# Kernel optimization log

Measured on AMD Instinct MI355X. Metric: run time of the kernel, lower is better.

The kernel has to match this reference:

```python
"""Hybrid bidirectional encoder block (DEPTH layers, post-norm DeepNorm).

Each layer:
  proj = x @ w_in                       one combined input projection, columns split into
                                         [q (8x64) | k (2x64) | v (2x64) | u (512) | v_g (512)]
  attn = windowed GQA (|t-s| <= 128) with ALiBi bias and per-head sink logit, banded 128-blocks
  sgu  = chunked spatial gating: u * (W_s LN(v_g) + b) per 128-position chunk, 8 channel groups
  mix  = concat(RMSNorm(attn), RMSNorm(sgu)) @ w_out
  x    = LN1(alpha * x + mix)
  x    = LN2(alpha * x + relu(x @ w_ff1)^2 @ w_ff2)
Input x: (BATCH, SEQ, D_MODEL) float32. Output: (BATCH, SEQ, D_MODEL).
"""
import jax, jax.numpy as jnp
from jax import lax

D_MODEL = 1024
BATCH = 8
SEQ = 8192
DEPTH = 1

HEAD_DIM = 64
ATTN_WIDTH = D_MODEL // 2
N_Q_HEADS = ATTN_WIDTH // HEAD_DIM
N_KV_HEADS = max(1, N_Q_HEADS // 4)
Q_PER_KV = N_Q_HEADS // N_KV_HEADS
KV_WIDTH = N_KV_HEADS * HEAD_DIM
WINDOW = 128
BLOCK = 128
GMLP_WIDTH = D_MODEL - ATTN_WIDTH
GMLP_GROUPS = GMLP_WIDTH // HEAD_DIM
GMLP_GROUP_DIM = GMLP_WIDTH // GMLP_GROUPS
CHUNK = 128
MIX_WIDTH = ATTN_WIDTH + GMLP_WIDTH
D_FF = 4 * D_MODEL
IN_WIDTH = ATTN_WIDTH + 2 * KV_WIDTH + 2 * GMLP_WIDTH
SPLITS = [ATTN_WIDTH, ATTN_WIDTH + KV_WIDTH, ATTN_WIDTH + 2 * KV_WIDTH,
          ATTN_WIDTH + 2 * KV_WIDTH + GMLP_WIDTH]
ALPHA = (2.0 * DEPTH) ** 0.25
BETA = (8.0 * DEPTH) ** -0.25
LN_EPS = 1e-5
NEG_INF = -1e30


def layer_norm(x, g, b):
    xf = x.astype(jnp.float32)
    mu = jnp.mean(xf, axis=-1, keepdims=True)
    var = jnp.mean(jnp.square(xf - mu), axis=-1, keepdims=True)
    return ((xf - mu) * lax.rsqrt(var + LN_EPS) * g.astype(jnp.float32)
            + b.astype(jnp.float32)).astype(x.dtype)


def rms_norm(x, g):
    xf = x.astype(jnp.float32)
    ms = jnp.mean(jnp.square(xf), axis=-1, keepdims=True)
    return (xf * lax.rsqrt(ms + LN_EPS) * g.astype(jnp.float32)).astype(x.dtype)


def alibi_slopes():
    i = jnp.arange(1, N_Q_HEADS + 1, dtype=jnp.float32)
    return jnp.exp2(-8.0 * i / N_Q_HEADS)


def banded_window_attention(q, k, v, sink):
    B, S = q.shape[0], q.shape[1]
    nb = S // BLOCK
    qb = q.reshape(B, nb, BLOCK, N_KV_HEADS, Q_PER_KV, HEAD_DIM)
    pad = ((0, 0), (BLOCK, BLOCK), (0, 0))
    kp = jnp.pad(k, pad).reshape(B, nb + 2, BLOCK, N_KV_HEADS, HEAD_DIM)
    vp = jnp.pad(v, pad).reshape(B, nb + 2, BLOCK, N_KV_HEADS, HEAD_DIM)
    kb = jnp.concatenate([kp[:, :-2], kp[:, 1:-1], kp[:, 2:]], axis=2)
    vb = jnp.concatenate([vp[:, :-2], vp[:, 1:-1], vp[:, 2:]], axis=2)
    s = jnp.einsum('bnqgrd,bnkgd->bngrqk', qb, kb,
                   preferred_element_type=jnp.float32) * (HEAD_DIM ** -0.5)
    blk = jnp.arange(nb, dtype=jnp.int32)[:, None] * BLOCK
    q_pos = blk + jnp.arange(BLOCK, dtype=jnp.int32)[None, :]
    k_pos = blk - BLOCK + jnp.arange(3 * BLOCK, dtype=jnp.int32)[None, :]
    dist = jnp.abs(q_pos[:, :, None] - k_pos[:, None, :])
    valid = (dist <= WINDOW) & (k_pos[:, None, :] >= 0) & (k_pos[:, None, :] < S)
    slopes = alibi_slopes().reshape(N_KV_HEADS, Q_PER_KV)
    bias = -slopes[None, :, :, None, None] * dist[:, None, None].astype(jnp.float32)
    s = jnp.where(valid[:, None, None], s + bias, NEG_INF)
    sink_b = sink.astype(jnp.float32).reshape(1, 1, N_KV_HEADS, Q_PER_KV, 1, 1)
    m = jnp.maximum(jnp.max(s, axis=-1, keepdims=True), sink_b)
    e = jnp.exp(s - m)
    p = e / (jnp.sum(e, axis=-1, keepdims=True) + jnp.exp(sink_b - m))
    o = jnp.einsum('bngrqk,bnkgd->bnqgrd', p.astype(vb.dtype), vb)
    return o.reshape(B, S, ATTN_WIDTH)


def chunked_spatial_gating(u, vg, ln_g, ln_b, w_s, b_s):
    B, S = u.shape[0], u.shape[1]
    nc = S // CHUNK
    vn = layer_norm(vg, ln_g, ln_b).reshape(B, nc, CHUNK, GMLP_GROUPS, GMLP_GROUP_DIM)
    mixed = jnp.einsum('gts,bnsgc->bntgc', w_s, vn) + b_s.T[None, None, :, :, None]
    return u * mixed.reshape(B, S, GMLP_WIDTH)


def setup_inputs(seed: int = 0) -> dict:
    key = jax.random.key(seed)
    ks = jax.random.split(key, 16)
    f32 = jnp.float32
    L = DEPTH
    x = jax.random.normal(ks[0], (BATCH, SEQ, D_MODEL), f32)
    w_in = jax.random.normal(ks[1], (L, D_MODEL, IN_WIDTH), f32) * D_MODEL ** -0.5
    w_in = w_in.at[:, :, SPLITS[1]:SPLITS[2]].multiply(BETA)
    sink = 0.5 * jax.random.normal(ks[2], (L, N_Q_HEADS), f32)
    gmlp_ln_g = 1.0 + 0.05 * jax.random.normal(ks[3], (L, GMLP_WIDTH), f32)
    gmlp_ln_b = 0.02 * jax.random.normal(ks[4], (L, GMLP_WIDTH), f32)
    w_spatial = jax.random.normal(ks[5], (L, GMLP_GROUPS, CHUNK, CHUNK), f32) * CHUNK ** -0.5
    b_spatial = 1.0 + 0.1 * jax.random.normal(ks[6], (L, GMLP_GROUPS, CHUNK), f32)
    attn_norm_g = 1.0 + 0.05 * jax.random.normal(ks[7], (L, ATTN_WIDTH), f32)
    gmlp_norm_g = 1.0 + 0.05 * jax.random.normal(ks[8], (L, GMLP_WIDTH), f32)
    w_out = jax.random.normal(ks[9], (L, MIX_WIDTH, D_MODEL), f32) * (MIX_WIDTH ** -0.5 * BETA)
    ln1_g = 1.0 + 0.05 * jax.random.normal(ks[10], (L, D_MODEL), f32)
    ln1_b = 0.02 * jax.random.normal(ks[11], (L, D_MODEL), f32)
    w_ff1 = jax.random.normal(ks[12], (L, D_MODEL, D_FF), f32) * (D_MODEL ** -0.5 * BETA)
    w_ff2 = jax.random.normal(ks[13], (L, D_FF, D_MODEL), f32) * (D_FF ** -0.5 * BETA)
    ln2_g = 1.0 + 0.05 * jax.random.normal(ks[14], (L, D_MODEL), f32)
    ln2_b = 0.02 * jax.random.normal(ks[15], (L, D_MODEL), f32)
    return {"x": x, "w_in": w_in, "sink": sink, "gmlp_ln_g": gmlp_ln_g,
            "gmlp_ln_b": gmlp_ln_b, "w_spatial": w_spatial, "b_spatial": b_spatial,
            "attn_norm_g": attn_norm_g, "gmlp_norm_g": gmlp_norm_g, "w_out": w_out,
            "ln1_g": ln1_g, "ln1_b": ln1_b, "w_ff1": w_ff1, "w_ff2": w_ff2,
            "ln2_g": ln2_g, "ln2_b": ln2_b}


def reference(x, w_in, sink, gmlp_ln_g, gmlp_ln_b, w_spatial, b_spatial,
              attn_norm_g, gmlp_norm_g, w_out, ln1_g, ln1_b, w_ff1, w_ff2,
              ln2_g, ln2_b):
    for l in range(DEPTH):
        proj = jnp.einsum('bsd,de->bse', x, w_in[l])
        q, k, v, gu, gv = jnp.split(proj, SPLITS, axis=-1)
        attn = banded_window_attention(q, k, v, sink[l])
        gu = jax.nn.gelu(gu, approximate=False)
        gv = jax.nn.gelu(gv, approximate=False)
        sgu = chunked_spatial_gating(gu, gv, gmlp_ln_g[l], gmlp_ln_b[l],
                                     w_spatial[l], b_spatial[l])
        mixed = jnp.concatenate([rms_norm(attn, attn_norm_g[l]),
                                 rms_norm(sgu, gmlp_norm_g[l])], axis=-1)
        mix_out = jnp.einsum('bse,ed->bsd', mixed, w_out[l])
        x = layer_norm(ALPHA * x + mix_out, ln1_g[l], ln1_b[l])
        h = jnp.square(jax.nn.relu(jnp.einsum('bsd,df->bsf', x, w_ff1[l])))
        ff_out = jnp.einsum('bsf,fd->bsd', h, w_ff2[l])
        x = layer_norm(ALPHA * x + ff_out, ln2_g[l], ln2_b[l])
    return x
```

## Files before the change

kernel.hip:

```cpp
#include <hip/hip_runtime.h>
#include <hip/hip_cooperative_groups.h>
#include <cstdio>
#include <cstdint>
namespace cg = cooperative_groups;
#define MK_N_LAUNCHES 1
namespace pg8 {
#define PG8_LAS __attribute__((address_space(3)))
typedef unsigned short bf16_t;
typedef short bf16x8 __attribute__((ext_vector_type(8)));
typedef float f32x4 __attribute__((ext_vector_type(4)));
typedef unsigned u32x4 __attribute__((ext_vector_type(4)));
constexpr int BM = 256, BK = 64, HALF = 128, HTB = HALF * BK * 2  , STAGE_BYTES = 8 * HTB, NXCD = 8, WGM = 8;

__host__ __device__ __forceinline__ int lds_byte(int r, int c) { const int st = (r >> 4) * 2 + (c >> 5), rr = r & 15, cc = c & 31, ob = rr * 64 + cc * 2; return st * 1024 + (ob ^ (((ob >> 9) & 1) << 5)); }
__host__ __device__ __forceinline__ void stage_rc(int b, int& R, int& C) { const int st = b / 1024, sb = b % 1024, swz = sb ^ (((sb >> 9) & 1) << 5); R = (st >> 1) * 16 + swz / 64; C = (st & 1) * 32 + (swz % 64) / 2; }
__host__ __device__ __forceinline__ int perm32(int rho) { const int n = rho >> 4, i = rho & 15; return 8 * (i >> 2) + 4 * n + (i & 3); }

struct Unit { int pm, pn; };
struct Gemm { const bf16_t* A; const bf16_t* Bt; int M, N, K; };

struct StaticOrder {
    int nM, nN, nwg, G, c;
    __host__ __device__ void init(int M, int N, int G_, int c_) { nM = M / BM; nN = N / BM; nwg = nM * nN; G = G_; c = c_; }
    __host__ __device__ bool next(int i, Unit& u) const {
// ... 119 lines not shown
        const char* nA = has_next ? (const char*)g.A + (size_t)nxt.pm * tstep : cA; const char* nB = has_next ? (const char*)g.Bt + (size_t)nxt.pn * tstep : cB;
        for (int t = 0; t < nt; t += 2) {
            const bool last = (t == nt - 2);
            const char* a1 = cA + (size_t)(t + 1) * kstep;
            const char* a2 = last ? nA : cA + (size_t)(t + 2) * kstep; const char* b2 = last ? nB : cB + (size_t)(t + 2) * kstep;
            const char* a3 = a2 + kstep; const char* b3 = b2 + kstep;
            if (last && has_next) S.a_ready(nxt);
            if constexpr (SP2) {
            PG8_LDB(B0, 0, 0); PG8_LDB(B1, 0, 1); PG8_SCHED; PG8_LDA(At, 0, 0); PG8_STAGE(PG8_SA(1, 1), a1 + hstep, voffA);
            PG8_WAIT_V(8); PG8_WAIT_L(0); PG8_BAR; PG8_MMA(0, 0, At, B0); PG8_MMA(0, 1, At, B1); PG8_BAR; PG8_SCHED;
            PG8_LDA(At, 0, 1); PG8_STAGE(PG8_SB(0, 0), b2, voffB); PG8_STAGE(PG8_SB(0, 1), b2 + hstep, voffB); PG8_STAGE(PG8_SA(0, 0), a2, voffA);
            PG8_WAIT_V(8); PG8_WAIT_L(0); PG8_BAR; PG8_MMA(1, 0, At, B0); PG8_MMA(1, 1, At, B1); PG8_BAR; PG8_SCHED;
            PG8_LDB(B0, 1, 0); PG8_LDB(B1, 1, 1); PG8_SCHED; PG8_LDA(At, 1, 0); PG8_STAGE(PG8_SA(0, 1), a2 + hstep, voffA);
            PG8_WAIT_V(8); PG8_WAIT_L(0); PG8_BAR; PG8_MMA(0, 0, At, B0); PG8_MMA(0, 1, At, B1); PG8_BAR; PG8_SCHED;
            PG8_LDA(At, 1, 1); PG8_STAGE(PG8_SB(1, 0), b3, voffB); PG8_STAGE(PG8_SB(1, 1), b3 + hstep, voffB); PG8_STAGE(PG8_SA(1, 0), a3, voffA);
            PG8_WAIT_V(8); PG8_WAIT_L(0); PG8_BAR; PG8_MMA(1, 0, At, B0); PG8_MMA(1, 1, At, B1); PG8_BAR; PG8_SCHED;
            } else {
            PG8_LDB(B0, 0, 0); PG8_SCHED; PG8_LDA(At, 0, 0); PG8_STAGE(PG8_SA(1, 1), a1 + hstep, voffA);
            PG8_WAIT_L(8); PG8_BAR; PG8_WAIT_L(0); PG8_MMA(0, 0, At, B0); PG8_BAR; PG8_SCHED;
            PG8_LDB(B1, 0, 1); PG8_STAGE(PG8_SB(0, 0), b2, voffB);
            PG8_BAR; PG8_WAIT_L(0); PG8_MMA(0, 1, At, B1); PG8_BAR;
            PG8_LDA(At, 0, 1); PG8_STAGE(PG8_SA(0, 0), a2, voffA);
            PG8_BAR; PG8_WAIT_L(0); PG8_MMA(1, 0, At, B0); PG8_BAR; PG8_SCHED;
            PG8_STAGE(PG8_SB(0, 1), b2 + hstep, voffB);
            PG8_WAIT_V(6); PG8_BAR; PG8_MMA(1, 1, At, B1); PG8_BAR;
            PG8_LDB(B0, 1, 0); PG8_SCHED; PG8_LDA(At, 1, 0); PG8_STAGE(PG8_SA(0, 1), a2 + hstep, voffA);
            PG8_WAIT_L(8); PG8_BAR; PG8_WAIT_L(0); PG8_MMA(0, 0, At, B0); PG8_BAR; PG8_SCHED;
            PG8_LDB(B1, 1, 1); PG8_STAGE(PG8_SB(1, 0), b3, voffB);
            PG8_BAR; PG8_WAIT_L(0); PG8_MMA(0, 1, At, B1); PG8_BAR;
            PG8_LDA(At, 1, 1); PG8_STAGE(PG8_SA(1, 0), a3, voffA);
            PG8_BAR; PG8_WAIT_L(0); PG8_MMA(1, 0, At, B0); PG8_BAR; PG8_SCHED;
            PG8_STAGE(PG8_SB(1, 1), b3 + hstep, voffB);
            PG8_WAIT_V(6); PG8_BAR; PG8_MMA(1, 1, At, B1); PG8_BAR;
            }
        }
        if constexpr (ALIGN_EPI) { if (wr == 0) PG8_BAR; }
        if constexpr (!Epi::AFTER_DRAIN) { E(acc, cur, wr, wc, fr, fq); S.done(cur); }
        if (!has_next) break;
#pragma unroll
        for (int a = 0; a < 2; ++a)
#pragma unroll
            for (int b = 0; b < 2; ++b)
#pragma unroll
                for (int m = 0; m < 4; ++m)
#pragma unroll
                    for (int n = 0; n < 2; ++n) acc[a][b][m][n] = (f32x4){0.f, 0.f, 0.f, 0.f};
        cur = nxt; cA = nA; cB = nB; ++ui;
        if constexpr (ALIGN_EPI) { if (wr == 1) PG8_BAR; }
    }
    PG8_WAIT_V(0);
    if constexpr (!ALIGN_EPI) { if (wr == 0) PG8_BAR; }
    PG8_BAR;
    if constexpr (Epi::AFTER_DRAIN) { E.fused(acc, cur, wr, wc, fr, fq, lds, wid, lane); S.done(cur); }
#undef PG8_SA
#undef PG8_SB
#undef PG8_STAGE
#undef PG8_LDA
#undef PG8_LDB
#undef PG8_MMA
#undef PG8_WAIT_V
#undef PG8_WAIT_L
#undef PG8_BAR
#undef PG8_SCHED
}
}

constexpr int BATCH = 8, SEQ = 8192, DM = 1024, MROWS = BATCH * SEQ, NIN = 1792, FF = 4096;
constexpr int COL_K = 512, COL_V = 640, COL_U = 768, COL_VG = 1280;
constexpr float ALPHA = 1.18920711500272f;
constexpr float LN_EPS = 1e-5f, LOG2E = 1.4426950408889634f, QSCALE = 0.125f * LOG2E;
constexpr int NWAVES = 8, NTHREADS = NWAVES * 64;
constexpr int LDS_BYTES = 147456;
#ifndef MK_N_LAUNCHES
#define MK_N_LAUNCHES 1
#endif
constexpr int N_PHASES = 8;

constexpr size_t MiB = 1u << 20;
constexpr size_t WS_WIN = 2 * MiB, WS_WOUT = 6 * MiB, WS_WF1 = 8 * MiB, WS_WF2 = 16 * MiB, WS_WSP = 24 * MiB;
constexpr size_t WS_X1 = 32 * MiB;
constexpr size_t WS_XB = 160 * MiB;
constexpr size_t WS_PROJ = 288 * MiB;
constexpr size_t WS_MIX = 512 * MiB;
constexpr size_t WS_H = 512 * MiB;
constexpr size_t WS_END = 1024 * MiB;

typedef unsigned short bf16_t;
typedef short bf16x8 __attribute__((ext_vector_type(8)));
typedef short s16x4 __attribute__((ext_vector_type(4)));
typedef float f32x4 __attribute__((ext_vector_type(4)));
typedef float f32x16 __attribute__((ext_vector_type(16)));
typedef unsigned u32x4 __attribute__((ext_vector_type(4)));
typedef unsigned u32x2 __attribute__((ext_vector_type(2)));
#define LAS __attribute__((address_space(3)))
using pg8::cvtpk;
__device__ __forceinline__ float bflo(unsigned w) { return __uint_as_float(w << 16); }
__device__ __forceinline__ float bfhi(unsigned w) { return __uint_as_float(w & 0xffff0000u); }
__device__ __forceinline__ float wave_sum(float v) {
#pragma unroll
    for (int o = 1; o < 64; o <<= 1) v += __shfl_xor(v, o);
    return v;
}

__device__ __forceinline__ void p0_transpose_item(const float* W, int K, int N, bf16_t* WT, LAS float* scr, int item, int lane) {
    const int nblk = N / 32, kb = item / nblk, nb = item % nblk, k0 = 64 * kb, n0 = 32 * nb;
#pragma unroll 8
    for (int i = 0; i < 32; ++i) { const int kk = 2 * i + (lane >> 5); scr[kk * 33 + (lane & 31)] = W[(size_t)(k0 + kk) * N + n0 + (lane & 31)]; }
    asm volatile("s_waitcnt lgkmcnt(0)" ::: "memory");
    const int c = lane & 7;
#pragma unroll
    for (int j = 0; j < 4; ++j) { const int n = (lane >> 3) + 8 * j; const LAS float* s = scr + (8 * c) * 33 + n;
        u32x4 o; o.x = cvtpk(s[0 * 33], s[1 * 33]); o.y = cvtpk(s[2 * 33], s[3 * 33]); o.z = cvtpk(s[4 * 33], s[5 * 33]); o.w = cvtpk(s[6 * 33], s[7 * 33]);
        *(u32x4*)(WT + (size_t)(n0 + n) * K + k0 + 8 * c) = o; }
    asm volatile("s_waitcnt lgkmcnt(0)" ::: "memory");
}
__device__ __forceinline__ void row_to_bf16(const float* xrow, bf16_t* orow, int lane) {
    const f32x4* xr = (const f32x4*)xrow + lane; u32x2* o8 = (u32x2*)orow + lane;
    f32x4 v[4];
#pragma unroll
    for (int j = 0; j < 4; ++j) v[j] = xr[64 * j];
#pragma unroll
    for (int j = 0; j < 4; ++j) { u32x2 w; w.x = cvtpk(v[j].x, v[j].y); w.y = cvtpk(v[j].z, v[j].w); o8[64 * j] = w; }
}
__device__ __forceinline__ void ln_row(const float* xrow, const f32x4 (&g)[4], const f32x4 (&b)[4], bf16_t* oh, float* of, int lane) {
    const f32x4* xr = (const f32x4*)xrow + lane;
    f32x4 v[4]; float s = 0.f;
#pragma unroll
    for (int j = 0; j < 4; ++j) { v[j] = xr[64 * j]; s += (v[j].x + v[j].y) + (v[j].z + v[j].w); }
    const float mean = wave_sum(s) * (1.f / DM); float s2 = 0.f;
#pragma unroll
    for (int j = 0; j < 4; ++j) { v[j] = v[j] - mean; s2 += (v[j].x * v[j].x + v[j].y * v[j].y) + (v[j].z * v[j].z + v[j].w * v[j].w); }
    const float rstd = 1.f / sqrtf(wave_sum(s2) * (1.f / DM) + LN_EPS);
#pragma unroll
    for (int j = 0; j < 4; ++j) { const f32x4 o = v[j] * rstd * g[j] + b[j];
        if (oh) { u32x2 w; w.x = cvtpk(o.x, o.y); w.y = cvtpk(o.z, o.w); ((u32x2*)oh + lane)[64 * j] = w; }
        else ((f32x4*)of + lane)[64 * j] = o; }
}

namespace mix {
constexpr int KS = 144, VS = 192;
constexpr int OFF_K = 0, OFF_V = 384 * KS;
constexpr int VNS = 1088;
constexpr int OFF_SSQA = 128 * VNS;
constexpr int OFF_SSQ8 = OFF_SSQA + 1024;
static_assert(OFF_V + 384 * VS <= OFF_SSQA && OFF_SSQ8 + 4096 <= LDS_BYTES, "P2 LDS map");

__device__ __forceinline__ bf16x8 tr_frag(const LAS unsigned char* p0, const LAS unsigned char* p1) {
    const s16x4 lo = __builtin_bit_cast(s16x4, __builtin_amdgcn_ds_read_tr16_b64_v4i16((LAS s16x4*)p0));
    const s16x4 hi = __builtin_bit_cast(s16x4, __builtin_amdgcn_ds_read_tr16_b64_v4i16((LAS s16x4*)p1));
    return (bf16x8){lo[0], lo[1], lo[2], lo[3], hi[0], hi[1], hi[2], hi[3]};
}
#define MFMA32(a, b, c) __builtin_amdgcn_mfma_f32_32x32x16_bf16((a), (b), (c), 0, 0, 0)

__device__ __forceinline__ void attn_unit(LAS unsigned char* lds, const bf16_t* __restrict__ proj, bf16_t* __restrict__ mixed, const float* __restrict__ sink, const float* __restrict__ ga, int b, int n) {
    const int tid = threadIdx.x, lane = tid & 63, r32 = lane & 31, h = lane >> 5, wid = __builtin_amdgcn_readfirstlane(tid >> 6), qs = wid & 3, hp = wid >> 2;
    const size_t row0 = (size_t)b * SEQ + (size_t)n * 128;
    const int qrel = 32 * qs + r32;
    const bf16_t* qrow = proj + (row0 + qrel) * NIN;
    const int grp = lane >> 4, i16 = lane & 15, qq = i16 >> 2, pp = i16 & 3;
    const int vlane = (4 * h + qq) * VS + (16 * (grp & 1) + 4 * pp) * 2;
    const int klane = r32 * KS + h * 16;
    unsigned held[4][16]; float ssq = 0.f;
#pragma unroll
    for (int g = 0; g < 2; ++g) {
        __syncthreads();
#pragma unroll
        for (int i = 0; i < 6; ++i) { const int c = tid + NTHREADS * i, j = c >> 3, ch = c & 7, kpos = n * 128 - 128 + j;
            u32x4 kv = {0u, 0u, 0u, 0u}, vv = {0u, 0u, 0u, 0u};
            if (kpos >= 0 && kpos < SEQ) { const bf16_t* src = proj + ((size_t)b * SEQ + kpos) * NIN + COL_K + g * 64 + ch * 8; kv = *(const u32x4*)src; vv = *(const u32x4*)(src + (COL_V - COL_K)); }
            *(LAS u32x4*)(lds + OFF_K + j * KS + ch * 16) = kv; *(LAS u32x4*)(lds + OFF_V + j * VS + ch * 16) = vv; }
        __syncthreads();
#pragma unroll
        for (int hh = 0; hh < 2; ++hh) {
            const int head = 4 * g + 2 * hp + hh;
            bf16x8 qr[4];
#pragma unroll
            for (int d0 = 0; d0 < 4; ++d0) qr[d0] = *(const bf16x8*)(qrow + head * 64 + d0 * 16 + h * 8);
            float m = sink[head] * LOG2E, l = (h == 0) ? 1.f : 0.f;
            f32x16 o0 = {}, o1 = {};
            const float slope2 = __builtin_amdgcn_exp2f(-(float)(head + 1)) * LOG2E;
            for (int kt = 0; kt < 9; ++kt) {
                const int j0 = 32 * (qs + kt);
                f32x16 p = {};
                const LAS unsigned char* kp = lds + OFF_K + j0 * KS + klane;
#pragma unroll
                for (int d0 = 0; d0 < 4; ++d0) { const bf16x8 kf = *(const LAS bf16x8*)(kp + d0 * 32); p = MFMA32(kf, qr[d0], p); }
                float tm = -1e30f;
#pragma unroll
                for (int r = 0; r < 16; ++r) { const int krel = j0 + (r & 3) + 8 * (r >> 2) + 4 * h - 128; const int dd = qrel - krel, dist = dd < 0 ? -dd : dd; const int kabs = n * 128 + krel;
                    const bool valid = (dist <= 128) && (kabs >= 0) && (kabs < SEQ);
                    const float s = valid ? p[r] - slope2 * (float)dist : -1e30f; p[r] = s; tm = fmaxf(tm, s); }
                tm = fmaxf(tm, __shfl_xor(tm, 32));
                const float mn = fmaxf(m, tm), f = __builtin_amdgcn_exp2f(m - mn); m = mn; l *= f;
#pragma unroll
                for (int r = 0; r < 16; ++r) { o0[r] *= f; o1[r] *= f; }
                float ls = 0.f;
#pragma unroll
                for (int r = 0; r < 16; ++r) { p[r] = __builtin_amdgcn_exp2f(p[r] - m); ls += p[r]; }
                l += ls;
                u32x4 w0, w1;
                w0.x = cvtpk(p[0], p[1]); w0.y = cvtpk(p[2], p[3]); w0.z = cvtpk(p[4], p[5]); w0.w = cvtpk(p[6], p[7]);
                w1.x = cvtpk(p[8], p[9]); w1.y = cvtpk(p[10], p[11]); w1.z = cvtpk(p[12], p[13]); w1.w = cvtpk(p[14], p[15]);
                const bf16x8 pb0 = __builtin_bit_cast(bf16x8, w0), pb1 = __builtin_bit_cast(bf16x8, w1);
                const LAS unsigned char* vp = lds + OFF_V + j0 * VS + vlane;
                o0 = MFMA32(tr_frag(vp, vp + 8 * VS), pb0, o0);
                o1 = MFMA32(tr_frag(vp + 64, vp + 8 * VS + 64), pb0, o1);
                o0 = MFMA32(tr_frag(vp + 16 * VS, vp + 24 * VS), pb1, o0);
                o1 = MFMA32(tr_frag(vp + 16 * VS + 64, vp + 24 * VS + 64), pb1, o1);
            }
            l += __shfl_xor(l, 32);
            const float inv = 1.f / l;
#pragma unroll
            for (int r = 0; r < 16; ++r) { o0[r] *= inv; o1[r] *= inv; ssq += o0[r] * o0[r] + o1[r] * o1[r]; }
#pragma unroll
            for (int r = 0; r < 8; ++r) { held[g * 2 + hh][r] = cvtpk(o0[2 * r], o0[2 * r + 1]); held[g * 2 + hh][8 + r] = cvtpk(o1[2 * r], o1[2 * r + 1]); }
        }
    }
    ssq += __shfl_xor(ssq, 32);
    LAS float* ssqA = (LAS float*)(lds + OFF_SSQA);
    if (h == 0) ssqA[hp * 128 + qrel] = ssq;
    __syncthreads();
    const float tot = ssqA[qrel] + ssqA[128 + qrel]; const float rstd = 1.f / sqrtf(tot * (1.f / 512.f) + LN_EPS);
    bf16_t* orow = mixed + (row0 + qrel) * DM;
#pragma unroll
    for (int x = 0; x < 4; ++x) { const int head = 4 * (x >> 1) + 2 * hp + (x & 1);
#pragma unroll
        for (int db = 0; db < 2; ++db)
#pragma unroll
            for (int rq = 0; rq < 4; ++rq) { const int d = head * 64 + 32 * db + 8 * rq + 4 * h; const f32x4 g4 = *(const f32x4*)(ga + d);
                const unsigned wa = held[x][db * 8 + 2 * rq], wb = held[x][db * 8 + 2 * rq + 1];
                u32x2 w; w.x = cvtpk(bflo(wa) * rstd * g4.x, bfhi(wa) * rstd * g4.y); w.y = cvtpk(bflo(wb) * rstd * g4.z, bfhi(wb) * rstd * g4.w);
                *(u32x2*)(orow + d) = w; } }
}

template <bool STORE>
__device__ __forceinline__ void sgu_pass(LAS unsigned char* lds, const bf16_t* __restrict__ proj, bf16_t* __restrict__ mixed, const bf16_t* __restrict__ wsb, const float* __restrict__ bsp, const float* __restrict__ gn, size_t row0) {
    const int tid = threadIdx.x, lane = tid & 63, r32 = lane & 31, h = lane >> 5, g = __builtin_amdgcn_readfirstlane(tid >> 6);
    const int grp = lane >> 4, i16 = lane & 15, qq = i16 >> 2, pp = i16 & 3;
    const int vnlane = (8 * h + qq) * VNS + (64 * g + 16 * (grp & 1) + 4 * pp) * 2;
    LAS float* ssq8 = (LAS float*)(lds + OFF_SSQ8);
    for (int tb = 0; tb < 4; ++tb) {
        const int t = 32 * tb + r32;
        f32x16 a0 = {}, a1 = {};
        const bf16_t* wrow = wsb + (size_t)(g * 128 + t) * 128 + 8 * h;
#pragma unroll
        for (int ks = 0; ks < 8; ++ks) { const bf16x8 wf = *(const bf16x8*)(wrow + 16 * ks); const LAS unsigned char* vp = lds + ks * 16 * VNS + vnlane;
            a0 = MFMA32(tr_frag(vp, vp + 4 * VNS), wf, a0); a1 = MFMA32(tr_frag(vp + 64, vp + 4 * VNS + 64), wf, a1); }
        const float bs = bsp[g * 128 + t];
        const bf16_t* gurow = proj + (row0 + t) * NIN + COL_U + 64 * g;
        float rstd = 0.f;
        if (STORE) { float tot = 0.f;
#pragma unroll
            for (int gg = 0; gg < 8; ++gg) tot += ssq8[gg * 128 + t];
            rstd = 1.f / sqrtf(tot * (1.f / 512.f) + LN_EPS); }
        float ss = 0.f;
#pragma unroll
        for (int db = 0; db < 2; ++db)
#pragma unroll
            for (int rq = 0; rq < 4; ++rq) { const int c = 32 * db + 8 * rq + 4 * h; const u32x2 w = *(const u32x2*)(gurow + c);
                const f32x16& a = db ? a1 : a0;
                const float v0 = bflo(w.x) * (a[4 * rq + 0] + bs), v1 = bfhi(w.x) * (a[4 * rq + 1] + bs), v2 = bflo(w.y) * (a[4 * rq + 2] + bs), v3 = bfhi(w.y) * (a[4 * rq + 3] + bs);
                if (STORE) { const f32x4 g4 = *(const f32x4*)(gn + 64 * g + c); u32x2 o; o.x = cvtpk(v0 * rstd * g4.x, v1 * rstd * g4.y); o.y = cvtpk(v2 * rstd * g4.z, v3 * rstd * g4.w);
                    *(u32x2*)(mixed + (row0 + t) * DM + 512 + 64 * g + c) = o; }
                else ss += (v0 * v0 + v1 * v1) + (v2 * v2 + v3 * v3); }
        if (!STORE) { ss += __shfl_xor(ss, 32); if (h == 0) ssq8[g * 128 + t] = ss; }
    }
}
__device__ __forceinline__ void sgu_unit(LAS unsigned char* lds, const bf16_t* __restrict__ proj, bf16_t* __restrict__ mixed, const float* __restrict__ lng, const float* __restrict__ lnb,
                                         const bf16_t* __restrict__ wsb, const float* __restrict__ bsp, const float* __restrict__ gn, int b, int n) {
    const int tid = threadIdx.x, lane = tid & 63, wid = __builtin_amdgcn_readfirstlane(tid >> 6);
    const size_t row0 = (size_t)b * SEQ + (size_t)n * 128;
    __syncthreads();
    { const f32x4 ga = *(const f32x4*)(lng + lane * 8), gb = *(const f32x4*)(lng + lane * 8 + 4), ba = *(const f32x4*)(lnb + lane * 8), bb = *(const f32x4*)(lnb + lane * 8 + 4);
      for (int i = 0; i < 16; ++i) { const int t = wid * 16 + i; const u32x4 w = *(const u32x4*)(proj + (row0 + t) * NIN + COL_VG + lane * 8);
        float v[8] = {bflo(w.x), bfhi(w.x), bflo(w.y), bfhi(w.y), bflo(w.z), bfhi(w.z), bflo(w.w), bfhi(w.w)};
        float s = 0.f;
#pragma unroll
        for (int k = 0; k < 8; ++k) s += v[k];
        const float mean = wave_sum(s) * (1.f / 512.f); float s2 = 0.f;
#pragma unroll
        for (int k = 0; k < 8; ++k) { v[k] -= mean; s2 += v[k] * v[k]; }
        const float rstd = 1.f / sqrtf(wave_sum(s2) * (1.f / 512.f) + LN_EPS);
        u32x4 o; o.x = cvtpk(v[0] * rstd * ga.x + ba.x, v[1] * rstd * ga.y + ba.y); o.y = cvtpk(v[2] * rstd * ga.z + ba.z, v[3] * rstd * ga.w + ba.w);
        o.z = cvtpk(v[4] * rstd * gb.x + bb.x, v[5] * rstd * gb.y + bb.y); o.w = cvtpk(v[6] * rstd * gb.z + bb.z, v[7] * rstd * gb.w + bb.w);
        *(LAS u32x4*)(lds + t * VNS + lane * 16) = o; } }
    __syncthreads();
    sgu_pass<false>(lds, proj, mixed, wsb, bsp, gn, row0);
    __syncthreads();
    sgu_pass<true>(lds, proj, mixed, wsb, bsp, gn, row0);
}
}

struct Args { const float* in[16]; float* out; unsigned char* ws; int ph_lo, ph_hi; };
__global__ void __launch_bounds__(NTHREADS, 2) fwd_kernel(Args args) {
    extern __shared__ __attribute__((aligned(16))) unsigned char lds_raw[];
    LAS unsigned char* lds = (LAS unsigned char*)lds_raw;
    cg::grid_group grid = cg::this_grid();
    const int tid = threadIdx.x, lane = tid & 63, wave = __builtin_amdgcn_readfirstlane(tid >> 6);
    const int G = gridDim.x, bx = blockIdx.x;
    const int vcu = (G % 8 == 0) ? (bx % 8) * (G / 8) + bx / 8 : bx;
    const int gw = vcu * NWAVES + wave, NGW = G * NWAVES;
    unsigned char* ws = args.ws;
    const float* x = args.in[0]; const float* w_in = args.in[1]; const float* sink = args.in[2]; const float* lng = args.in[3]; const float* lnb = args.in[4];
    const float* w_sp = args.in[5]; const float* b_sp = args.in[6]; const float* ga = args.in[7]; const float* gn = args.in[8]; const float* w_out = args.in[9];
    const float* ln1g = args.in[10]; const float* ln1b = args.in[11]; const float* w_f1 = args.in[12]; const float* w_f2 = args.in[13]; const float* ln2g = args.in[14]; const float* ln2b = args.in[15];
    bf16_t* WIN = (bf16_t*)(ws + WS_WIN); bf16_t* WOUT = (bf16_t*)(ws + WS_WOUT); bf16_t* WF1 = (bf16_t*)(ws + WS_WF1); bf16_t* WF2 = (bf16_t*)(ws + WS_WF2); bf16_t* WSP = (bf16_t*)(ws + WS_WSP);
    bf16_t* X1 = (bf16_t*)(ws + WS_X1); bf16_t* XB = (bf16_t*)(ws + WS_XB); bf16_t* PROJ = (bf16_t*)(ws + WS_PROJ); bf16_t* MIX = (bf16_t*)(ws + WS_MIX); bf16_t* HB = (bf16_t*)(ws + WS_H);
    float* out = args.out;
    const int lo = args.ph_lo, hi = args.ph_hi;
#define IN(k) (lo <= (k) && (k) < hi)
#define SEAM(k) do { if (IN(k) && IN((k) + 1)) grid.sync(); } while (0)

    if (IN(0)) {
        LAS float* scr = (LAS float*)(lds + wave * 16384);
        constexpr int I_IN = (DM / 64) * (NIN / 32), I_OUT = (DM / 64) * (DM / 32), I_F1 = (DM / 64) * (FF / 32), I_F2 = (FF / 64) * (DM / 32), I_SP = 8 * 128 * 128 / 512;
        constexpr int NITEMS = I_IN + I_OUT + I_F1 + I_F2 + I_SP;
        for (int it = gw; it < NITEMS; it += NGW) {
            int r = it;
            if (r < I_IN) { p0_transpose_item(w_in, DM, NIN, WIN, scr, r, lane); continue; } r -= I_IN;
            if (r < I_OUT) { p0_transpose_item(w_out, DM, DM, WOUT, scr, r, lane); continue; } r -= I_OUT;
            if (r < I_F1) { p0_transpose_item(w_f1, DM, FF, WF1, scr, r, lane); continue; } r -= I_F1;
            if (r < I_F2) { p0_transpose_item(w_f2, FF, DM, WF2, scr, r, lane); continue; } r -= I_F2;
            { const size_t e = (size_t)r * 512 + lane * 8; const f32x4 a = *(const f32x4*)(w_sp + e), b = *(const f32x4*)(w_sp + e + 4);
              u32x4 o; o.x = cvtpk(a.x, a.y); o.y = cvtpk(a.z, a.w); o.z = cvtpk(b.x, b.y); o.w = cvtpk(b.z, b.w); *(u32x4*)(WSP + e) = o; }
        }
        for (int m = gw; m < MROWS; m += NGW) row_to_bf16(x + (size_t)m * DM, XB + (size_t)m * DM, lane);
    }
    SEAM(0);
    if (IN(1)) {
        pg8::Gemm g{XB, WIN, MROWS, NIN, DM}; pg8::StaticOrder S; S.init(MROWS, NIN, G, bx);
        pg8::EpiAct E{PROJ, NIN, 0, QSCALE};
        pg8::gemm_phase<pg8::EpiAct, pg8::StaticOrder, true, true>(lds, g, S, E);
    }
    SEAM(1);
    if (IN(2)) {
        constexpr int NU = BATCH * (SEQ / 128);
        const int per = (NU + G - 1) / G;
        for (int i = 0; i < per; ++i) { const int u = vcu * per + i; if (u >= NU) break;
            const int b = u / (SEQ / 128), n = u % (SEQ / 128);
            mix::attn_unit(lds, PROJ, MIX, sink, ga, b, n);
            mix::sgu_unit(lds, PROJ, MIX, lng, lnb, WSP, b_sp, gn, b, n); }
    }
    SEAM(2);
    if (IN(3)) {
        pg8::Gemm g{MIX, WOUT, MROWS, DM, DM}; pg8::StaticOrder S; S.init(MROWS, DM, G, bx);
        pg8::EpiRes E{x, nullptr, out, DM, ALPHA};
        pg8::gemm_phase<pg8::EpiRes, pg8::StaticOrder, true, true>(lds, g, S, E);
    }
    SEAM(3);
    if (IN(4)) {
        f32x4 g4[4], b4[4];
#pragma unroll
        for (int j = 0; j < 4; ++j) { g4[j] = ((const f32x4*)ln1g + lane)[64 * j]; b4[j] = ((const f32x4*)ln1b + lane)[64 * j]; }
        for (int m = gw; m < MROWS; m += NGW) ln_row(out + (size_t)m * DM, g4, b4, X1 + (size_t)m * DM, nullptr, lane);
    }
    SEAM(4);
    if (IN(5)) {
        pg8::Gemm g{X1, WF1, MROWS, FF, DM}; pg8::StaticOrder S; S.init(MROWS, FF, G, bx);
        pg8::EpiAct E{HB, FF, 1, 1.f};
        pg8::gemm_phase<pg8::EpiAct, pg8::StaticOrder, true, true>(lds, g, S, E);
    }
    SEAM(5);
    if (IN(6)) {
        pg8::Gemm g{HB, WF2, MROWS, DM, FF}; pg8::StaticOrder S; S.init(MROWS, DM, G, bx);
        pg8::EpiRes E{nullptr, X1, out, DM, ALPHA};
        pg8::gemm_phase<pg8::EpiRes, pg8::StaticOrder, true, true>(lds, g, S, E);
    }
    SEAM(6);
    if (IN(7)) {
        f32x4 g4[4], b4[4];
#pragma unroll
        for (int j = 0; j < 4; ++j) { g4[j] = ((const f32x4*)ln2g + lane)[64 * j]; b4[j] = ((const f32x4*)ln2b + lane)[64 * j]; }
        for (int m = gw; m < MROWS; m += NGW) ln_row(out + (size_t)m * DM, g4, b4, nullptr, out + (size_t)m * DM, lane);
    }
#undef IN
#undef SEAM
}

extern "C" void kernel_launch(void* const* d_in, const int* in_sizes, int n_in, void* d_out, int out_size, void* d_ws, size_t ws_size, hipStream_t stream) {
    static int grid = 0;
    if (grid == 0) {
        if (n_in != 16 || in_sizes[0] != MROWS * DM || out_size != MROWS * DM || ws_size < WS_END) {
            fprintf(stderr, "kernel_launch: unexpected shapes (n_in %d, in0 %d, out %d, ws %zu); nothing launched\n", n_in, n_in > 0 ? in_sizes[0] : -1, out_size, ws_size); grid = -1; return; }
        int dev = 0, cus = 0, per_cu = 0;
        if (hipGetDevice(&dev) != hipSuccess || hipDeviceGetAttribute(&cus, hipDeviceAttributeMultiprocessorCount, dev) != hipSuccess) { grid = -1; return; }
        if (hipFuncSetAttribute((const void*)fwd_kernel, hipFuncAttributeMaxDynamicSharedMemorySize, LDS_BYTES) != hipSuccess) { fprintf(stderr, "kernel_launch: hipFuncSetAttribute failed\n"); grid = -1; return; }
        if (hipOccupancyMaxActiveBlocksPerMultiprocessor(&per_cu, (const void*)fwd_kernel, NTHREADS, LDS_BYTES) != hipSuccess || per_cu < 1) { fprintf(stderr, "kernel_launch: occupancy query says %d blocks per CU\n", per_cu); per_cu = 1; }
        (void)hipGetLastError();
        grid = cus * per_cu;
    }
    if (grid < 0) return;
    Args a{};
    for (int i = 0; i < 16; ++i) a.in[i] = (const float*)d_in[i];
    a.out = (float*)d_out; a.ws = (unsigned char*)d_ws;
    if (MK_N_LAUNCHES == 1) {
        a.ph_lo = 0; a.ph_hi = N_PHASES;
        void* kargs[] = {&a};
        const hipError_t e = hipLaunchCooperativeKernel((const void*)fwd_kernel, dim3(grid), dim3(NTHREADS), kargs, LDS_BYTES, stream);
        if (e != hipSuccess) fprintf(stderr, "kernel_launch: cooperative launch failed: %s (grid %d)\n", hipGetErrorString(e), grid);
    } else {
        for (int k = 0; k < N_PHASES; ++k) { a.ph_lo = k; a.ph_hi = k + 1;
            hipLaunchKernelGGL(fwd_kernel, dim3(grid), dim3(NTHREADS), LDS_BYTES, stream, a); }
    }
}
```

Baseline: 2.015 ms.

## Prefetch K/V and gating inputs, skip empty attention tiles, single-pass SGU

Attention now prefetches the second K/V group into registers while the first is consumed. It skips key tiles that are entirely out of range at sequence edges, applies the band mask only on edge tiles, and rescales the running max only when it grows. The spatial gating unit drops its two-pass recompute: it keeps gated outputs in registers, prefetches the spatial weights (re-laid-out in phase 0 for coalesced reads) and the u/v_g rows, and uses permlane swaps for wider stores. Register pressure rises considerably, and probe macros for repeating phases are added but off by default.

After: 1.935 ms. 4.0% less time.

```diff
diff --git a/kernel.hip b/kernel.hip
--- a/kernel.hip
+++ b/kernel.hip
@@ -295,8 +295,20 @@
 }
 #define MFMA32(a, b, c) __builtin_amdgcn_mfma_f32_32x32x16_bf16((a), (b), (c), 0, 0, 0)
 
+__device__ __forceinline__ void kv_fetch(u32x4 (&pk)[6], u32x4 (&pv)[6], const bf16_t* __restrict__ proj, int b, int n, int g, int tid) {
+#pragma unroll
+    for (int i = 0; i < 6; ++i) { const int c = tid + NTHREADS * i, j = c >> 3, ch = c & 7, kpos = n * 128 - 128 + j;
+        pk[i] = (u32x4){0u, 0u, 0u, 0u}; pv[i] = (u32x4){0u, 0u, 0u, 0u};
+        if (kpos >= 0 && kpos < SEQ) { const bf16_t* src = proj + ((size_t)b * SEQ + kpos) * NIN + COL_K + g * 64 + ch * 8; pk[i] = *(const u32x4*)src; pv[i] = *(const u32x4*)(src + (COL_V - COL_K)); } }
+}
+__device__ __forceinline__ void kv_commit(LAS unsigned char* lds, const u32x4 (&pk)[6], const u32x4 (&pv)[6], int tid) {
+#pragma unroll
+    for (int i = 0; i < 6; ++i) { const int c = tid + NTHREADS * i, j = c >> 3, ch = c & 7;
+        *(LAS u32x4*)(lds + OFF_K + j * KS + ch * 16) = pk[i]; *(LAS u32x4*)(lds + OFF_V + j * VS + ch * 16) = pv[i]; }
+}
 __device__ __forceinline__ void attn_unit(LAS unsigned char* lds, const bf16_t* __restrict__ proj, bf16_t* __restrict__ mixed, const float* __restrict__ sink, const float* __restrict__ ga, int b, int n) {
-    const int tid = threadIdx.x, lane = tid & 63, r32 = lane & 31, h = lane >> 5, wid = __builtin_amdgcn_readfirstlane(tid >> 6), qs = wid & 3, hp = wid >> 2;
+    int tid = threadIdx.x; asm volatile("" : "+v"(tid));
+    const int lane = tid & 63, r32 = lane & 31, h = lane >> 5, wid = __builtin_amdgcn_readfirstlane(tid >> 6), qs = wid & 3, hp = wid >> 2;
     const size_t row0 = (size_t)b * SEQ + (size_t)n * 128;
     const int qrel = 32 * qs + r32;
     const bf16_t* qrow = proj + (row0 + qrel) * NIN;
@@ -304,39 +316,50 @@
     const int vlane = (4 * h + qq) * VS + (16 * (grp & 1) + 4 * pp) * 2;
     const int klane = r32 * KS + h * 16;
     unsigned held[4][16]; float ssq = 0.f;
+    u32x4 pk[6], pv[6];
+    kv_fetch(pk, pv, proj, b, n, 0, tid);
+    const int kt_lo = (n == 0) ? ((4 - qs) > 0 ? 4 - qs : 0) : 0;
+    const int kt_hi = (n == SEQ / 128 - 1) ? ((8 - qs) < 9 ? 8 - qs : 9) : 9;
 #pragma unroll
     for (int g = 0; g < 2; ++g) {
+        bf16x8 qr[4];
+#pragma unroll
+        for (int d0 = 0; d0 < 4; ++d0) qr[d0] = *(const bf16x8*)(qrow + (4 * g + 2 * hp) * 64 + d0 * 16 + h * 8);
         __syncthreads();
-#pragma unroll
-        for (int i = 0; i < 6; ++i) { const int c = tid + NTHREADS * i, j = c >> 3, ch = c & 7, kpos = n * 128 - 128 + j;
-            u32x4 kv = {0u, 0u, 0u, 0u}, vv = {0u, 0u, 0u, 0u};
-            if (kpos >= 0 && kpos < SEQ) { const bf16_t* src = proj + ((size_t)b * SEQ + kpos) * NIN + COL_K + g * 64 + ch * 8; kv = *(const u32x4*)src; vv = *(const u32x4*)(src + (COL_V - COL_K)); }
-            *(LAS u32x4*)(lds + OFF_K + j * KS + ch * 16) = kv; *(LAS u32x4*)(lds + OFF_V + j * VS + ch * 16) = vv; }
+        kv_commit(lds, pk, pv, tid);
+        if (g == 0) kv_fetch(pk, pv, proj, b, n, 1, tid);
         __syncthreads();
 #pragma unroll
         for (int hh = 0; hh < 2; ++hh) {
             const int head = 4 * g + 2 * hp + hh;
-            bf16x8 qr[4];
-#pragma unroll
-            for (int d0 = 0; d0 < 4; ++d0) qr[d0] = *(const bf16x8*)(qrow + head * 64 + d0 * 16 + h * 8);
+            if (hh == 1) {
+#pragma unroll
+                for (int d0 = 0; d0 < 4; ++d0) qr[d0] = *(const bf16x8*)(qrow + head * 64 + d0 * 16 + h * 8); }
             float m = sink[head] * LOG2E, l = (h == 0) ? 1.f : 0.f;
             f32x16 o0 = {}, o1 = {};
             const float slope2 = __builtin_amdgcn_exp2f(-(float)(head + 1)) * LOG2E;
-            for (int kt = 0; kt < 9; ++kt) {
+            for (int kt = kt_lo; kt < kt_hi; ++kt) {
                 const int j0 = 32 * (qs + kt);
                 f32x16 p = {};
                 const LAS unsigned char* kp = lds + OFF_K + j0 * KS + klane;
 #pragma unroll
                 for (int d0 = 0; d0 < 4; ++d0) { const bf16x8 kf = *(const LAS bf16x8*)(kp + d0 * 32); p = MFMA32(kf, qr[d0], p); }
+                const float fb = (float)(qrel - (j0 + 4 * h - 128));
                 float tm = -1e30f;
-#pragma unroll
-                for (int r = 0; r < 16; ++r) { const int krel = j0 + (r & 3) + 8 * (r >> 2) + 4 * h - 128; const int dd = qrel - krel, dist = dd < 0 ? -dd : dd; const int kabs = n * 128 + krel;
-                    const bool valid = (dist <= 128) && (kabs >= 0) && (kabs < SEQ);
-                    const float s = valid ? p[r] - slope2 * (float)dist : -1e30f; p[r] = s; tm = fmaxf(tm, s); }
+                if (kt == 0 || kt == 8) {
+#pragma unroll
+                    for (int r = 0; r < 16; ++r) { const float t = fb - (float)((r & 3) + 8 * (r >> 2)); float s = __builtin_fmaf(-slope2, __builtin_fabsf(t), p[r]);
+                        s = (__builtin_fabsf(t) <= 128.f) ? s : -1e30f; p[r] = s; tm = fmaxf(tm, s); }
+                } else {
+#pragma unroll
+                    for (int r = 0; r < 16; ++r) { const float t = fb - (float)((r & 3) + 8 * (r >> 2)); const float s = __builtin_fmaf(-slope2, __builtin_fabsf(t), p[r]); p[r] = s; tm = fmaxf(tm, s); }
+                }
                 tm = fmaxf(tm, __shfl_xor(tm, 32));
-                const float mn = fmaxf(m, tm), f = __builtin_amdgcn_exp2f(m - mn); m = mn; l *= f;
-#pragma unroll
-                for (int r = 0; r < 16; ++r) { o0[r] *= f; o1[r] *= f; }
+                if (__builtin_amdgcn_ballot_w64(tm > m)) {
+                    const float mn = fmaxf(m, tm), f = __builtin_amdgcn_exp2f(m - mn); m = mn; l *= f;
+#pragma unroll
+                    for (int r = 0; r < 16; ++r) { o0[r] *= f; o1[r] *= f; }
+                }
                 float ls = 0.f;
 #pragma unroll
                 for (int r = 0; r < 16; ++r) { p[r] = __builtin_amdgcn_exp2f(p[r] - m); ls += p[r]; }
@@ -376,61 +399,102 @@
                 *(u32x2*)(orow + d) = w; } }
 }
 
-template <bool STORE>
-__device__ __forceinline__ void sgu_pass(LAS unsigned char* lds, const bf16_t* __restrict__ proj, bf16_t* __restrict__ mixed, const bf16_t* __restrict__ wsb, const float* __restrict__ bsp, const float* __restrict__ gn, size_t row0) {
-    const int tid = threadIdx.x, lane = tid & 63, r32 = lane & 31, h = lane >> 5, g = __builtin_amdgcn_readfirstlane(tid >> 6);
+__device__ __forceinline__ void swap32(unsigned& a, unsigned& b) { auto rr = __builtin_amdgcn_permlane32_swap(a, b, false, false); a = rr[0]; b = rr[1]; }
+__device__ __forceinline__ void sgu_compute(LAS unsigned char* lds, const bf16_t* __restrict__ proj, bf16_t* __restrict__ mixed, const bf16_t* __restrict__ wsf, const float* __restrict__ bsp, const float* __restrict__ gn, size_t row0) {
+    int tid = threadIdx.x; asm volatile("" : "+v"(tid));
+    const int lane = tid & 63, r32 = lane & 31, h = lane >> 5, g = __builtin_amdgcn_readfirstlane(tid >> 6);
     const int grp = lane >> 4, i16 = lane & 15, qq = i16 >> 2, pp = i16 & 3;
     const int vnlane = (8 * h + qq) * VNS + (64 * g + 16 * (grp & 1) + 4 * pp) * 2;
     LAS float* ssq8 = (LAS float*)(lds + OFF_SSQ8);
+    unsigned hv[4][16];
+    bf16x8 wf[8];
+    const bf16_t* wbase = wsf + (size_t)g * 4 * 8 * 512 + lane * 8;
+#pragma unroll
+    for (int ks = 0; ks < 8; ++ks) wf[ks] = *(const bf16x8*)(wbase + ks * 512);
+#pragma unroll
     for (int tb = 0; tb < 4; ++tb) {
         const int t = 32 * tb + r32;
+        const bf16_t* gurow = proj + (row0 + t) * NIN + COL_U + 64 * g + 8 * h;
+        u32x4 gl[4];
+#pragma unroll
+        for (int e = 0; e < 4; ++e) gl[e] = *(const u32x4*)(gurow + 16 * e);
+        const float bs = bsp[g * 128 + t];
+        bf16x8 wn[8];
+        if (tb < 3) {
+#pragma unroll
+            for (int ks = 0; ks < 8; ++ks) wn[ks] = *(const bf16x8*)(wbase + ((tb + 1) * 8 + ks) * 512); }
         f32x16 a0 = {}, a1 = {};
-        const bf16_t* wrow = wsb + (size_t)(g * 128 + t) * 128 + 8 * h;
-#pragma unroll
-        for (int ks = 0; ks < 8; ++ks) { const bf16x8 wf = *(const bf16x8*)(wrow + 16 * ks); const LAS unsigned char* vp = lds + ks * 16 * VNS + vnlane;
-            a0 = MFMA32(tr_frag(vp, vp + 4 * VNS), wf, a0); a1 = MFMA32(tr_frag(vp + 64, vp + 4 * VNS + 64), wf, a1); }
-        const float bs = bsp[g * 128 + t];
-        const bf16_t* gurow = proj + (row0 + t) * NIN + COL_U + 64 * g;
-        float rstd = 0.f;
-        if (STORE) { float tot = 0.f;
-#pragma unroll
-            for (int gg = 0; gg < 8; ++gg) tot += ssq8[gg * 128 + t];
-            rstd = 1.f / sqrtf(tot * (1.f / 512.f) + LN_EPS); }
+#pragma unroll
+        for (int ks = 0; ks < 8; ++ks) { const LAS unsigned char* vp = lds + ks * 16 * VNS + vnlane;
+            a0 = MFMA32(tr_frag(vp, vp + 4 * VNS), wf[ks], a0); a1 = MFMA32(tr_frag(vp + 64, vp + 4 * VNS + 64), wf[ks], a1); }
         float ss = 0.f;
 #pragma unroll
-        for (int db = 0; db < 2; ++db)
-#pragma unroll
-            for (int rq = 0; rq < 4; ++rq) { const int c = 32 * db + 8 * rq + 4 * h; const u32x2 w = *(const u32x2*)(gurow + c);
-                const f32x16& a = db ? a1 : a0;
-                const float v0 = bflo(w.x) * (a[4 * rq + 0] + bs), v1 = bfhi(w.x) * (a[4 * rq + 1] + bs), v2 = bflo(w.y) * (a[4 * rq + 2] + bs), v3 = bfhi(w.y) * (a[4 * rq + 3] + bs);
-                if (STORE) { const f32x4 g4 = *(const f32x4*)(gn + 64 * g + c); u32x2 o; o.x = cvtpk(v0 * rstd * g4.x, v1 * rstd * g4.y); o.y = cvtpk(v2 * rstd * g4.z, v3 * rstd * g4.w);
-                    *(u32x2*)(mixed + (row0 + t) * DM + 512 + 64 * g + c) = o; }
-                else ss += (v0 * v0 + v1 * v1) + (v2 * v2 + v3 * v3); }
-        if (!STORE) { ss += __shfl_xor(ss, 32); if (h == 0) ssq8[g * 128 + t] = ss; }
+        for (int e = 0; e < 4; ++e) {
+            unsigned x0 = gl[e].x, x1 = gl[e].y, y0 = gl[e].z, y1 = gl[e].w;
+            swap32(x0, y0); swap32(x1, y1);
+            const f32x16& a = (e >> 1) ? a1 : a0; const int rq = 2 * (e & 1);
+            const float v0 = bflo(x0) * (a[4 * rq + 0] + bs), v1 = bfhi(x0) * (a[4 * rq + 1] + bs), v2 = bflo(x1) * (a[4 * rq + 2] + bs), v3 = bfhi(x1) * (a[4 * rq + 3] + bs);
+            const float v4 = bflo(y0) * (a[4 * rq + 4] + bs), v5 = bfhi(y0) * (a[4 * rq + 5] + bs), v6 = bflo(y1) * (a[4 * rq + 6] + bs), v7 = bfhi(y1) * (a[4 * rq + 7] + bs);
+            ss += ((v0 * v0 + v1 * v1) + (v2 * v2 + v3 * v3)) + ((v4 * v4 + v5 * v5) + (v6 * v6 + v7 * v7));
+            hv[tb][4 * e + 0] = cvtpk(v0, v1); hv[tb][4 * e + 1] = cvtpk(v2, v3); hv[tb][4 * e + 2] = cvtpk(v4, v5); hv[tb][4 * e + 3] = cvtpk(v6, v7); }
+        ss += __shfl_xor(ss, 32); if (h == 0) ssq8[g * 128 + t] = ss;
+        if (tb < 3) {
+#pragma unroll
+            for (int ks = 0; ks < 8; ++ks) wf[ks] = wn[ks]; }
+    }
+    __syncthreads();
+#pragma unroll
+    for (int tb = 0; tb < 4; ++tb) {
+        const int t = 32 * tb + r32;
+        float tot = 0.f;
+#pragma unroll
+        for (int gg = 0; gg < 8; ++gg) tot += ssq8[gg * 128 + t];
+        const float rstd = 1.f / sqrtf(tot * (1.f / 512.f) + LN_EPS);
+        bf16_t* orow = mixed + (row0 + t) * DM + 512 + 64 * g + 8 * h;
+#pragma unroll
+        for (int e = 0; e < 4; ++e) { const int db = e >> 1, rq = 2 * (e & 1);
+            const f32x4 ge = *(const f32x4*)(gn + 64 * g + 32 * db + 8 * rq + 4 * h), go = *(const f32x4*)(gn + 64 * g + 32 * db + 8 * rq + 8 + 4 * h);
+            const unsigned w0 = hv[tb][4 * e + 0], w1 = hv[tb][4 * e + 1], w2 = hv[tb][4 * e + 2], w3 = hv[tb][4 * e + 3];
+            unsigned x0 = cvtpk(bflo(w0) * rstd * ge.x, bfhi(w0) * rstd * ge.y), x1 = cvtpk(bflo(w1) * rstd * ge.z, bfhi(w1) * rstd * ge.w);
+            unsigned y0 = cvtpk(bflo(w2) * rstd * go.x, bfhi(w2) * rstd * go.y), y1 = cvtpk(bflo(w3) * rstd * go.z, bfhi(w3) * rstd * go.w);
+            swap32(x0, y0); swap32(x1, y1);
+            *(u32x4*)(orow + 16 * e) = (u32x4){x0, x1, y0, y1}; }
     }
 }
 __device__ __forceinline__ void sgu_unit(LAS unsigned char* lds, const bf16_t* __restrict__ proj, bf16_t* __restrict__ mixed, const float* __restrict__ lng, const float* __restrict__ lnb,
                                          const bf16_t* __restrict__ wsb, const float* __restrict__ bsp, const float* __restrict__ gn, int b, int n) {
-    const int tid = threadIdx.x, lane = tid & 63, wid = __builtin_amdgcn_readfirstlane(tid >> 6);
+    int tid = threadIdx.x; asm volatile("" : "+v"(tid));
+    const int lane = tid & 63, wid = __builtin_amdgcn_readfirstlane(tid >> 6);
     const size_t row0 = (size_t)b * SEQ + (size_t)n * 128;
+    const f32x4 ga = *(const f32x4*)(lng + lane * 8), gb = *(const f32x4*)(lng + lane * 8 + 4), ba = *(const f32x4*)(lnb + lane * 8), bb = *(const f32x4*)(lnb + lane * 8 + 4);
+    u32x4 vw[8];
+#pragma unroll
+    for (int i = 0; i < 8; ++i) vw[i] = *(const u32x4*)(proj + (row0 + wid * 16 + i) * NIN + COL_VG + lane * 8);
     __syncthreads();
-    { const f32x4 ga = *(const f32x4*)(lng + lane * 8), gb = *(const f32x4*)(lng + lane * 8 + 4), ba = *(const f32x4*)(lnb + lane * 8), bb = *(const f32x4*)(lnb + lane * 8 + 4);
-      for (int i = 0; i < 16; ++i) { const int t = wid * 16 + i; const u32x4 w = *(const u32x4*)(proj + (row0 + t) * NIN + COL_VG + lane * 8);
-        float v[8] = {bflo(w.x), bfhi(w.x), bflo(w.y), bfhi(w.y), bflo(w.z), bfhi(w.z), bflo(w.w), bfhi(w.w)};
-        float s = 0.f;
-#pragma unroll
-        for (int k = 0; k < 8; ++k) s += v[k];
-        const float mean = wave_sum(s) * (1.f / 512.f); float s2 = 0.f;
-#pragma unroll
-        for (int k = 0; k < 8; ++k) { v[k] -= mean; s2 += v[k] * v[k]; }
-        const float rstd = 1.f / sqrtf(wave_sum(s2) * (1.f / 512.f) + LN_EPS);
-        u32x4 o; o.x = cvtpk(v[0] * rstd * ga.x + ba.x, v[1] * rstd * ga.y + ba.y); o.y = cvtpk(v[2] * rstd * ga.z + ba.z, v[3] * rstd * ga.w + ba.w);
-        o.z = cvtpk(v[4] * rstd * gb.x + bb.x, v[5] * rstd * gb.y + bb.y); o.w = cvtpk(v[6] * rstd * gb.z + bb.z, v[7] * rstd * gb.w + bb.w);
-        *(LAS u32x4*)(lds + t * VNS + lane * 16) = o; } }
+#pragma unroll
+    for (int hb = 0; hb < 2; ++hb) {
+        u32x4 vc[8];
+#pragma unroll
+        for (int i = 0; i < 8; ++i) vc[i] = vw[i];
+        if (hb == 0) {
+#pragma unroll
+            for (int i = 0; i < 8; ++i) vw[i] = *(const u32x4*)(proj + (row0 + wid * 16 + 8 + i) * NIN + COL_VG + lane * 8); }
+#pragma unroll
+        for (int i = 0; i < 8; ++i) { const int t = wid * 16 + hb * 8 + i; const u32x4 w = vc[i];
+            float v[8] = {bflo(w.x), bfhi(w.x), bflo(w.y), bfhi(w.y), bflo(w.z), bfhi(w.z), bflo(w.w), bfhi(w.w)};
+            float s = 0.f;
+#pragma unroll
+            for (int k = 0; k < 8; ++k) s += v[k];
+            const float mean = wave_sum(s) * (1.f / 512.f); float s2 = 0.f;
+#pragma unroll
+            for (int k = 0; k < 8; ++k) { v[k] -= mean; s2 += v[k] * v[k]; }
+            const float rstd = 1.f / sqrtf(wave_sum(s2) * (1.f / 512.f) + LN_EPS);
+            u32x4 o; o.x = cvtpk(v[0] * rstd * ga.x + ba.x, v[1] * rstd * ga.y + ba.y); o.y = cvtpk(v[2] * rstd * ga.z + ba.z, v[3] * rstd * ga.w + ba.w);
+            o.z = cvtpk(v[4] * rstd * gb.x + bb.x, v[5] * rstd * gb.y + bb.y); o.w = cvtpk(v[6] * rstd * gb.z + bb.z, v[7] * rstd * gb.w + bb.w);
+            *(LAS u32x4*)(lds + t * VNS + lane * 16) = o; }
+    }
     __syncthreads();
-    sgu_pass<false>(lds, proj, mixed, wsb, bsp, gn, row0);
-    __syncthreads();
-    sgu_pass<true>(lds, proj, mixed, wsb, bsp, gn, row0);
+    sgu_compute(lds, proj, mixed, wsb, bsp, gn, row0);
 }
 }
 
@@ -439,7 +503,8 @@
     extern __shared__ __attribute__((aligned(16))) unsigned char lds_raw[];
     LAS unsigned char* lds = (LAS unsigned char*)lds_raw;
     cg::grid_group grid = cg::this_grid();
-    const int tid = threadIdx.x, lane = tid & 63, wave = __builtin_amdgcn_readfirstlane(tid >> 6);
+    int tid = threadIdx.x; asm volatile("" : "+v"(tid));
+    const int lane = tid & 63, wave = __builtin_amdgcn_readfirstlane(tid >> 6);
     const int G = gridDim.x, bx = blockIdx.x;
     const int vcu = (G % 8 == 0) ? (bx % 8) * (G / 8) + bx / 8 : bx;
     const int gw = vcu * NWAVES + wave, NGW = G * NWAVES;
@@ -453,8 +518,12 @@
     const int lo = args.ph_lo, hi = args.ph_hi;
 #define IN(k) (lo <= (k) && (k) < hi)
 #define SEAM(k) do { if (IN(k) && IN((k) + 1)) grid.sync(); } while (0)
-
-    if (IN(0)) {
+#ifndef PROBE_PHASE
+#define PROBE_PHASE -1
+#endif
+#define REPS(k) for (int rep_ = 0; rep_ < ((k) == PROBE_PHASE ? 2 : 1); ++rep_, ((k) == PROBE_PHASE && rep_ == 1 ? grid.sync() : (void)0))
+
+    REPS(0) if (IN(0)) {
         LAS float* scr = (LAS float*)(lds + wave * 16384);
         constexpr int I_IN = (DM / 64) * (NIN / 32), I_OUT = (DM / 64) * (DM / 32), I_F1 = (DM / 64) * (FF / 32), I_F2 = (FF / 64) * (DM / 32), I_SP = 8 * 128 * 128 / 512;
         constexpr int NITEMS = I_IN + I_OUT + I_F1 + I_F2 + I_SP;
@@ -464,53 +533,57 @@
             if (r < I_OUT) { p0_transpose_item(w_out, DM, DM, WOUT, scr, r, lane); continue; } r -= I_OUT;
             if (r < I_F1) { p0_transpose_item(w_f1, DM, FF, WF1, scr, r, lane); continue; } r -= I_F1;
             if (r < I_F2) { p0_transpose_item(w_f2, FF, DM, WF2, scr, r, lane); continue; } r -= I_F2;
-            { const size_t e = (size_t)r * 512 + lane * 8; const f32x4 a = *(const f32x4*)(w_sp + e), b = *(const f32x4*)(w_sp + e + 4);
-              u32x4 o; o.x = cvtpk(a.x, a.y); o.y = cvtpk(a.z, a.w); o.z = cvtpk(b.x, b.y); o.w = cvtpk(b.z, b.w); *(u32x4*)(WSP + e) = o; }
+            { const int sg = r >> 5, stb = (r >> 3) & 3, sks = r & 7;
+              const float* src = w_sp + ((size_t)(sg * 128 + 32 * stb + (lane & 31))) * 128 + 16 * sks + 8 * (lane >> 5); const f32x4 a = *(const f32x4*)src, b = *(const f32x4*)(src + 4);
+              u32x4 o; o.x = cvtpk(a.x, a.y); o.y = cvtpk(a.z, a.w); o.z = cvtpk(b.x, b.y); o.w = cvtpk(b.z, b.w); *(u32x4*)(WSP + (size_t)r * 512 + lane * 8) = o; }
         }
         for (int m = gw; m < MROWS; m += NGW) row_to_bf16(x + (size_t)m * DM, XB + (size_t)m * DM, lane);
     }
     SEAM(0);
-    if (IN(1)) {
+    REPS(1) if (IN(1)) {
         pg8::Gemm g{XB, WIN, MROWS, NIN, DM}; pg8::StaticOrder S; S.init(MROWS, NIN, G, bx);
         pg8::EpiAct E{PROJ, NIN, 0, QSCALE};
         pg8::gemm_phase<pg8::EpiAct, pg8::StaticOrder, true, true>(lds, g, S, E);
     }
     SEAM(1);
-    if (IN(2)) {
+    REPS(2) if (IN(2)) {
         constexpr int NU = BATCH * (SEQ / 128);
         const int per = (NU + G - 1) / G;
         for (int i = 0; i < per; ++i) { const int u = vcu * per + i; if (u >= NU) break;
             const int b = u / (SEQ / 128), n = u % (SEQ / 128);
-            mix::attn_unit(lds, PROJ, MIX, sink, ga, b, n);
-            mix::sgu_unit(lds, PROJ, MIX, lng, lnb, WSP, b_sp, gn, b, n); }
+#ifndef PROBE_P2
+#define PROBE_P2 0
+#endif
+            for (int rp = 0; rp < (PROBE_P2 == 1 ? 2 : 1); ++rp) mix::attn_unit(lds, PROJ, MIX, sink, ga, b, n);
+            for (int rp = 0; rp < (PROBE_P2 == 2 ? 2 : 1); ++rp) mix::sgu_unit(lds, PROJ, MIX, lng, lnb, WSP, b_sp, gn, b, n); }
     }
     SEAM(2);
-    if (IN(3)) {
+    REPS(3) if (IN(3)) {
         pg8::Gemm g{MIX, WOUT, MROWS, DM, DM}; pg8::StaticOrder S; S.init(MROWS, DM, G, bx);
         pg8::EpiRes E{x, nullptr, out, DM, ALPHA};
         pg8::gemm_phase<pg8::EpiRes, pg8::StaticOrder, true, true>(lds, g, S, E);
     }
     SEAM(3);
-    if (IN(4)) {
+    REPS(4) if (IN(4)) {
         f32x4 g4[4], b4[4];
 #pragma unroll
         for (int j = 0; j < 4; ++j) { g4[j] = ((const f32x4*)ln1g + lane)[64 * j]; b4[j] = ((const f32x4*)ln1b + lane)[64 * j]; }
         for (int m = gw; m < MROWS; m += NGW) ln_row(out + (size_t)m * DM, g4, b4, X1 + (size_t)m * DM, nullptr, lane);
     }
     SEAM(4);
-    if (IN(5)) {
+    REPS(5) if (IN(5)) {
         pg8::Gemm g{X1, WF1, MROWS, FF, DM}; pg8::StaticOrder S; S.init(MROWS, FF, G, bx);
         pg8::EpiAct E{HB, FF, 1, 1.f};
         pg8::gemm_phase<pg8::EpiAct, pg8::StaticOrder, true, true>(lds, g, S, E);
     }
     SEAM(5);
-    if (IN(6)) {
+    REPS(6) if (IN(6)) {
         pg8::Gemm g{HB, WF2, MROWS, DM, FF}; pg8::StaticOrder S; S.init(MROWS, DM, G, bx);
         pg8::EpiRes E{nullptr, X1, out, DM, ALPHA};
         pg8::gemm_phase<pg8::EpiRes, pg8::StaticOrder, true, true>(lds, g, S, E);
     }
     SEAM(6);
-    if (IN(7)) {
+    REPS(7) if (IN(7)) {
         f32x4 g4[4], b4[4];
 #pragma unroll
         for (int j = 0; j < 4; ++j) { g4[j] = ((const f32x4*)ln2g + lane)[64 * j]; b4[j] = ((const f32x4*)ln2b + lane)[64 * j]; }
```
